# Performance work log

Measured on AMD Instinct MI355X. Metric: run time of the kernel, lower is better.

Reference implementation:

```python
"""Hybrid streaming-encoder trunk: DEPTH post-norm (DeepNorm) layers, each a single
mixer sub-layer made of three parallel head groups that read the same residual
stream through ONE combined input projection and write through ONE output
projection:
  A  gated linear attention (GLA, low-rank data-dependent decay, chunk-wise state)
  B  differential softmax attention (two maps, learned lambda, per-head RMSNorm)
  C  DSA-style sparse attention: lightweight relu indexer -> top-k key selection ->
     gathered latent (MLA / multi-query form) attention
Every branch output is multiplied by a SiLU gate path of its own width.
All mixing is chunk-causal with CHUNK = 64 (a frame sees its own chunk and all
earlier chunks). No positional encoding.
Inputs : x (BATCH, SEQ, D_MODEL) float32 plus per-layer parameters stacked on a
         leading DEPTH axis.
Output : (BATCH, SEQ, D_MODEL)
"""
import math
import jax, jax.numpy as jnp
from jax import lax

D_MODEL = 4096
BATCH = 1
SEQ = 16384
DEPTH = 4

CHUNK = 64
Q_BLOCK = 128
D_MIX = D_MODEL

GLA_HEADS = 4
GLA_DV = D_MIX // 2 // GLA_HEADS
GLA_DK = GLA_DV // 2
GLA_GATE_RANK = 16
GLA_TAU = 16.0

DIFF_HEADS = 4
DIFF_DV = D_MIX // 4 // DIFF_HEADS
DIFF_DQK = DIFF_DV // 2

SPA_HEADS = 8
SPA_DV = D_MIX // 4 // SPA_HEADS
SPA_LAT = 256
IDX_HEADS = 16
IDX_DIM = 64
IDX_TOPK_MAX = 256

LN_EPS = 1e-5
RMS_EPS = 1e-6

IN_WIDTHS = (
    GLA_HEADS * GLA_DK,
    GLA_HEADS * GLA_DK,
    GLA_HEADS * GLA_DV,
    GLA_GATE_RANK,
    GLA_HEADS * GLA_DV,
    DIFF_HEADS * 2 * DIFF_DQK,
    DIFF_HEADS * 2 * DIFF_DQK,
    DIFF_HEADS * DIFF_DV,
    DIFF_HEADS * DIFF_DV,
    SPA_HEADS * SPA_LAT,
    SPA_LAT,
    IDX_HEADS * IDX_DIM,
    IDX_DIM,
    IDX_HEADS,
    SPA_HEADS * SPA_DV,
)
N_IN = sum(IN_WIDTHS)


def _split_points():
    pts, acc = [], 0
    for w in IN_WIDTHS[:-1]:
        acc += w
        pts.append(acc)
    return pts


def _layernorm(x, g, b):
    xf = x.astype(jnp.float32)
    mu = jnp.mean(xf, axis=-1, keepdims=True)
    var = jnp.mean(jnp.square(xf - mu), axis=-1, keepdims=True)
    y = (xf - mu) * lax.rsqrt(var + LN_EPS) * g.astype(jnp.float32) + b.astype(jnp.float32)
    return y.astype(x.dtype)


def _rmsnorm(x, g):
    xf = x.astype(jnp.float32)
    y = xf * lax.rsqrt(jnp.mean(jnp.square(xf), axis=-1, keepdims=True) + RMS_EPS) * g.astype(jnp.float32)
    return y.astype(x.dtype)


def _to_blocks(t, nb):
    b = t.shape[0]
    return jnp.moveaxis(t.reshape(b, nb, Q_BLOCK, *t.shape[2:]), 1, 0)


def _gla(q, k, v, a_lr, w_gate2, b_gate, norm_g):
    """Chunk-causal GLA: every frame of chunk c reads the gated state after chunk c.
    S_t = diag(alpha_t) S_{t-1} + k_t v_t^T,  alpha_t = sigmoid(x W1 W2 + b)^(1/tau)."""
    f32 = jnp.float32
    bsz, s, _ = q.shape
    nc = s // CHUNK
    shp_k = (bsz, nc, CHUNK, GLA_HEADS, GLA_DK)
    q = q.astype(f32).reshape(shp_k) * (GLA_DK ** -0.5)
    k = k.astype(f32).reshape(shp_k)
    v = v.astype(f32).reshape(bsz, nc, CHUNK, GLA_HEADS, GLA_DV)
    z = (a_lr @ w_gate2 + b_gate).astype(f32)
    log_a = (jax.nn.log_sigmoid(z) / GLA_TAU).reshape(shp_k)
    cum = jnp.cumsum(log_a, axis=2)
    total = cum[:, :, -1]
    k_dec = k * jnp.exp(total[:, :, None] - cum)

    def step(state, inp):
        q_c, k_c, v_c, tot_c = inp
        state = jnp.exp(tot_c)[..., None] * state + jnp.einsum('bchk,bchv->bhkv', k_c, v_c)
        o_c = jnp.einsum('bchk,bhkv->bchv', q_c, state)
        return state, o_c

    xs = (jnp.moveaxis(q, 1, 0), jnp.moveaxis(k_dec, 1, 0), jnp.moveaxis(v, 1, 0), jnp.moveaxis(total, 1, 0))
    s0 = jnp.zeros((bsz, GLA_HEADS, GLA_DK, GLA_DV), f32)
    _, o = lax.scan(step, s0, xs)
    o = jnp.moveaxis(o, 0, 1).reshape(bsz, s, GLA_HEADS, GLA_DV)
    o = _rmsnorm(o, norm_g)
    return o.reshape(bsz, s, GLA_HEADS * GLA_DV)


def _diff_attn(q, k, v, lam_params, norm_g, lam_init):
    """Differential attention with block-causal chunk mask, 128-query blocks."""
    bsz, s, _ = q.shape
    nb = s // Q_BLOCK
    q = q.reshape(bsz, s, DIFF_HEADS, 2, DIFF_DQK)
    k = k.reshape(bsz, s, DIFF_HEADS, 2, DIFF_DQK)
    v = v.reshape(bsz, s, DIFF_HEADS, DIFF_DV)
    lp = lam_params.astype(jnp.float32)
    lam = jnp.exp(jnp.sum(lp[0] * lp[1])) - jnp.exp(jnp.sum(lp[2] * lp[3])) + lam_init
    k_chunk = jnp.arange(s) // CHUNK
    scale = DIFF_DQK ** -0.5

    def block(args):
        q_blk, i = args
        q_chunk = (i * Q_BLOCK + jnp.arange(Q_BLOCK)) // CHUNK
        mask = k_chunk[None, :] <= q_chunk[:, None]
        sc = jnp.einsum('bqhmd,bkhmd->bhmqk', q_blk, k).astype(jnp.float32) * scale
        p = jax.nn.softmax(jnp.where(mask, sc, -jnp.inf), axis=-1)
        a = p[:, :, 0] - lam * p[:, :, 1]
        return jnp.einsum('bhqk,bkhd->bqhd', a.astype(v.dtype), v)

    o = lax.map(block, (_to_blocks(q, nb), jnp.arange(nb)))
    o = jnp.moveaxis(o, 0, 1).reshape(bsz, s, DIFF_HEADS, DIFF_DV)
    o = _rmsnorm(o, norm_g) * (1.0 - lam_init)
    return o.reshape(bsz, s, DIFF_HEADS * DIFF_DV)


def _sparse_attn(q, c_kv, iq, ik, iw, kv_norm_g, ik_ln_g, ik_ln_b, w_uv):
    """Indexer I[t,s] = sum_h w[t,h] relu(q_idx[t,h].k_idx[s]); keep top-k chunk-admissible
    keys per query, gather their latent vectors, multi-query attention in latent space,
    per-head value up-projection."""
    bsz, s, _ = q.shape
    nb = s // Q_BLOCK
    topk = min(IDX_TOPK_MAX, s // 4)
    c = _rmsnorm(c_kv, kv_norm_g)
    ik = _layernorm(ik, ik_ln_g, ik_ln_b)
    q = q.reshape(bsz, s, SPA_HEADS, SPA_LAT)
    iq = iq.reshape(bsz, s, IDX_HEADS, IDX_DIM)
    iw = iw.astype(jnp.float32) * (IDX_HEADS ** -0.5)
    k_chunk = jnp.arange(s) // CHUNK

    def block(args):
        q_blk, iq_blk, iw_blk, i = args
        q_chunk = (i * Q_BLOCK + jnp.arange(Q_BLOCK)) // CHUNK
        admissible = k_chunk[None, :] <= q_chunk[:, None]
        rel = jax.nn.relu(jnp.einsum('bqhd,bsd->bqhs', iq_blk, ik).astype(jnp.float32)) * (IDX_DIM ** -0.5)
        score = jnp.einsum('bqhs,bqh->bqs', rel, iw_blk)
        score = jnp.where(admissible[None], score, -jnp.inf)
        _, idx = lax.top_k(score, topk)
        valid = k_chunk[idx] <= q_chunk[None, :, None]
        c_sel = jax.vmap(lambda cb, ib: cb[ib])(c, idx)
        sc = jnp.einsum('bqhd,bqkd->bqhk', q_blk, c_sel).astype(jnp.float32) * (SPA_LAT ** -0.5)
        p = jax.nn.softmax(jnp.where(valid[:, :, None, :], sc, -jnp.inf), axis=-1).astype(c.dtype)
        o_lat = jnp.einsum('bqhk,bqkd->bqhd', p, c_sel)
        return jnp.einsum('bqhd,hde->bqhe', o_lat, w_uv)

    o = lax.map(block, (_to_blocks(q, nb), _to_blocks(iq, nb), _to_blocks(iw, nb), jnp.arange(nb)))
    o = jnp.moveaxis(o, 0, 1)
    return o.reshape(bsz, s, SPA_HEADS * SPA_DV)


def setup_inputs(seed: int = 0) -> dict:
    key = jax.random.key(seed)
    ks = jax.random.split(key, 16)
    f32 = jnp.float32
    beta = (8.0 * DEPTH) ** -0.25
    nrm = lambda k, shp, sc: jax.random.normal(k, shp, f32) * sc
    return {
        "x": nrm(ks[0], (BATCH, SEQ, D_MODEL), 1.0),
        "w_in": nrm(ks[1], (DEPTH, D_MODEL, N_IN), D_MODEL ** -0.5),
        "w_out": nrm(ks[2], (DEPTH, D_MIX, D_MODEL), beta * D_MIX ** -0.5),
        "gla_w_gate2": nrm(ks[3], (DEPTH, GLA_GATE_RANK, GLA_HEADS * GLA_DK), GLA_GATE_RANK ** -0.5),
        "gla_b_gate": nrm(ks[4], (DEPTH, GLA_HEADS * GLA_DK), 0.1),
        "gla_norm_g": 1.0 + nrm(ks[5], (DEPTH, GLA_DV), 0.02),
        "diff_lambda": nrm(ks[6], (DEPTH, 4, DIFF_DQK), 0.1),
        "diff_norm_g": 1.0 + nrm(ks[7], (DEPTH, DIFF_DV), 0.02),
        "spa_kv_norm_g": 1.0 + nrm(ks[8], (DEPTH, SPA_LAT), 0.02),
        "spa_ik_ln_g": 1.0 + nrm(ks[9], (DEPTH, IDX_DIM), 0.02),
        "spa_ik_ln_b": nrm(ks[10], (DEPTH, IDX_DIM), 0.02),
        "spa_w_uv": nrm(ks[11], (DEPTH, SPA_HEADS, SPA_LAT, SPA_DV), SPA_LAT ** -0.5),
        "post_ln_g": 1.0 + nrm(ks[12], (DEPTH, D_MODEL), 0.02),
        "post_ln_b": nrm(ks[13], (DEPTH, D_MODEL), 0.02),
    }


def reference(x, w_in, w_out, gla_w_gate2, gla_b_gate, gla_norm_g, diff_lambda, diff_norm_g,
              spa_kv_norm_g, spa_ik_ln_g, spa_ik_ln_b, spa_w_uv, post_ln_g, post_ln_b):
    alpha = (2.0 * DEPTH) ** 0.25
    pts = _split_points()
    for l in range(DEPTH):
        h = x @ w_in[l]
        (aq, ak, av, aa, ag, bq, bk, bv, bg, cq, ckv, ciq, cik, ciw, cg) = jnp.split(h, pts, axis=-1)
        o_a = _gla(aq, ak, av, aa, gla_w_gate2[l], gla_b_gate[l], gla_norm_g[l])
        o_a = (o_a.astype(jnp.float32) * jax.nn.silu(ag.astype(jnp.float32))).astype(x.dtype)
        lam_init = 0.8 - 0.6 * math.exp(-0.3 * l)
        o_b = _diff_attn(bq, bk, bv, diff_lambda[l], diff_norm_g[l], lam_init)
        o_b = (o_b.astype(jnp.float32) * jax.nn.silu(bg.astype(jnp.float32))).astype(x.dtype)
        o_c = _sparse_attn(cq, ckv, ciq, cik, ciw, spa_kv_norm_g[l], spa_ik_ln_g[l], spa_ik_ln_b[l], spa_w_uv[l])
        o_c = (o_c.astype(jnp.float32) * jax.nn.silu(cg.astype(jnp.float32))).astype(x.dtype)
        y = jnp.concatenate([o_a, o_b, o_c], axis=-1) @ w_out[l]
        x = _layernorm(alpha * x + y, post_ln_g[l], post_ln_b[l])
    return x
```

## Files before the change

kernel.hip:

```cpp
#include <hip/hip_runtime.h>
#include <cstdio>
#include <cstdint>

#define GAS __attribute__((address_space(1)))
#define LAS __attribute__((address_space(3)))
typedef unsigned short bf16_t;
typedef short s16x4 __attribute__((ext_vector_type(4)));
typedef float f32x16 __attribute__((ext_vector_type(16)));
typedef unsigned u32x2 __attribute__((ext_vector_type(2)));
typedef GAS unsigned gu32;

__device__ __forceinline__ int hw_lane() { int r; asm volatile("v_mbcnt_lo_u32_b32 %0, -1, 0\n\tv_mbcnt_hi_u32_b32 %0, -1, %0" : "=v"(r)); return r; }

constexpr int SEQ = 16384, DM = 4096, DEPTH = 4, NIN = 14688, NPAD = 14848;
constexpr int CHUNK = 64, NCHUNK = SEQ / CHUNK;
constexpr int C_AQ = 0, C_AK = 1024, C_AV = 2048, C_AG = 4096, C_BQ = 6144, C_BK = 7168, C_BV = 8192, C_BG = 9216, C_CQ = 10240,
              C_CKV = 12288, C_CIQ = 12544, C_CG = 13568, C_CIK = 14592, C_AA = 14656, C_CIW = 14672;
__host__ __device__ __forceinline__ int srccol(int n) {
    if (n < 4096) return n;
    if (n < 6144) return n + 16;
    if (n < 13568) return n + 16;
    if (n < 14592) return n + 96;
    if (n < 14656) return n - 1008;
    if (n < 14672) return n - 10560;
// ... 645 lines not shown
    const int gw = F.vcu * NWAVES + F.wave, NGW = F.G * NWAVES, lane = lane_;
    float lam;
    { const float* lp = dlam + (size_t)l * 512;
      const float p0 = lp[lane] * lp[128 + lane] + lp[64 + lane] * lp[192 + lane];
      const float p1 = lp[256 + lane] * lp[384 + lane] + lp[320 + lane] * lp[448 + lane];
      lam = expf(wave_sum(p0)) - expf(wave_sum(p1)) + lam_init; }
    { const float* g = gla_g + (size_t)l * 512;
      const f32x4 ga = *(const f32x4*)(g + 8 * lane), gb = *(const f32x4*)(g + 8 * lane + 4);
      for (int u0 = gw; u0 < SEQ * 4; u0 += 2 * NGW) {
          f32x4 a[2], b[2]; u32x4 gr[2]; float ss[2];
#pragma unroll
          for (int k = 0; k < 2; ++k) { const int u = u0 + k * NGW, t = u >> 2, hd = u & 3;
              const float* src = B_OA(F) + (size_t)t * 2048 + hd * 512 + 8 * lane;
              a[k] = *(const f32x4*)src; b[k] = *(const f32x4*)(src + 4);
              gr[k] = *(const u32x4*)(B_H(F) + (size_t)t * NPAD + C_AG + hd * 512 + 8 * lane);
              ss[k] = (a[k][0] * a[k][0] + a[k][1] * a[k][1]) + (a[k][2] * a[k][2] + a[k][3] * a[k][3]) + (b[k][0] * b[k][0] + b[k][1] * b[k][1]) + (b[k][2] * b[k][2] + b[k][3] * b[k][3]); }
          wave_sum2(ss[0], ss[1]);
#pragma unroll
          for (int k = 0; k < 2; ++k) { const int u = u0 + k * NGW, t = u >> 2, hd = u & 3;
              const float rs = rsqrtf(ss[k] * (1.f / 512.f) + 1e-6f);
              u32x4 o;
              o.x = cvtpk_c(a[k][0] * rs * ga[0] * silu(bflo(gr[k].x)), a[k][1] * rs * ga[1] * silu(bfhi(gr[k].x)));
              o.y = cvtpk_c(a[k][2] * rs * ga[2] * silu(bflo(gr[k].y)), a[k][3] * rs * ga[3] * silu(bfhi(gr[k].y)));
              o.z = cvtpk_c(b[k][0] * rs * gb[0] * silu(bflo(gr[k].z)), b[k][1] * rs * gb[1] * silu(bfhi(gr[k].z)));
              o.w = cvtpk_c(b[k][2] * rs * gb[2] * silu(bflo(gr[k].w)), b[k][3] * rs * gb[3] * silu(bfhi(gr[k].w)));
              *(u32x4*)(B_O(F) + (size_t)t * DM + hd * 512 + 8 * lane) = o; }
      } }
    { const float* g = diff_g + (size_t)l * 256;
      const f32x4 g4 = *(const f32x4*)(g + 4 * lane); const float post = 1.f - lam_init;
      for (int u0 = gw; u0 < SEQ * 4; u0 += 2 * NGW) {
          f32x4 d[2]; u32x2 gr[2]; float ss[2];
#pragma unroll
          for (int k = 0; k < 2; ++k) { const int u = u0 + k * NGW, t = u >> 2, hd = u & 3;
              const float* src = B_OD(F) + (size_t)t * 2048 + hd * 512 + 4 * lane;
              const f32x4 a0 = *(const f32x4*)src, a1 = *(const f32x4*)(src + 256);
              gr[k] = *(const u32x2*)(B_H(F) + (size_t)t * NPAD + C_BG + hd * 256 + 4 * lane);
              d[k] = a0 - a1 * lam;
              ss[k] = (d[k][0] * d[k][0] + d[k][1] * d[k][1]) + (d[k][2] * d[k][2] + d[k][3] * d[k][3]); }
          wave_sum2(ss[0], ss[1]);
#pragma unroll
          for (int k = 0; k < 2; ++k) { const int u = u0 + k * NGW, t = u >> 2, hd = u & 3;
              const float rs = rsqrtf(ss[k] * (1.f / 256.f) + 1e-6f) * post;
              u32x2 o;
              o.x = cvtpk_c(d[k][0] * rs * g4[0] * silu(bflo(gr[k].x)), d[k][1] * rs * g4[1] * silu(bfhi(gr[k].x)));
              o.y = cvtpk_c(d[k][2] * rs * g4[2] * silu(bflo(gr[k].y)), d[k][3] * rs * g4[3] * silu(bfhi(gr[k].y)));
              *(u32x2*)(B_O(F) + (size_t)t * DM + 2048 + hd * 256 + 4 * lane) = o; }
      } }
}

__device__ __forceinline__ void ln_phase(Frame& F, int l, const float* ln_g, const float* ln_b, float* outp, bool dry) {
    int lane_ = hw_lane(); asm volatile("" : "+v"(lane_));
    const int gw = F.vcu * NWAVES + F.wave, NGW = F.G * NWAVES, lane = lane_;
    const float* g = ln_g + (size_t)l * DM; const float* b = ln_b + (size_t)l * DM;
    float* dst = dry ? B_OA(F) : ((l == DEPTH - 1) ? outp : B_XF(F));
    for (int t = gw; t < SEQ; t += NGW) {
        const f32x4* xr = (const f32x4*)(B_XF(F) + (size_t)t * DM) + lane;
        f32x4 v[16]; float s = 0.f;
#pragma unroll
        for (int j = 0; j < 16; ++j) { v[j] = xr[64 * j]; s += (v[j][0] + v[j][1]) + (v[j][2] + v[j][3]); }
        const float mean = wave_sum(s) * (1.f / DM); float s2 = 0.f;
#pragma unroll
        for (int j = 0; j < 16; ++j) { v[j] = v[j] - mean; s2 += (v[j][0] * v[j][0] + v[j][1] * v[j][1]) + (v[j][2] * v[j][2] + v[j][3] * v[j][3]); }
        const float rstd = rsqrtf(wave_sum(s2) * (1.f / DM) + 1e-5f);
        f32x4* orow = (f32x4*)(dst + (size_t)t * DM) + lane;
        u32x2* brow = (u32x2*)(B_XB(F) + (size_t)t * DM) + lane;
#pragma unroll
        for (int j = 0; j < 16; ++j) {
            const f32x4 gg = *((const f32x4*)g + lane + 64 * j), bb = *((const f32x4*)b + lane + 64 * j);
            const f32x4 y = v[j] * rstd * gg + bb;
            orow[64 * j] = y;
            u32x2 w; w.x = cvtpk_c(y[0], y[1]); w.y = cvtpk_c(y[2], y[3]); brow[64 * j] = w;
        }
    }
}
namespace gla {
constexpr int KD_ROW = 144, Q_ROW = 528, V_ROW = 144;
constexpr int L_KD = 0, L_Q = L_KD + 256 * KD_ROW, L_V = L_Q + 64 * Q_ROW, L_DEC = L_V + 128 * V_ROW, L_END = L_DEC + 1024;
}
static_assert(gla::L_END <= MISC_OFF, "GLA LDS map");
__device__ __forceinline__ void gla_unit(Frame& F, int unit) {
    using namespace gla;
    int tid_ = (F.wave * 64 + hw_lane()); asm volatile("" : "+v"(tid_));
    const int tid = tid_, lane = tid & 63, c16 = lane & 15, g = lane >> 4, wave = F.wave;
    const int head = unit >> 2, blk = unit & 3;
    const int dv0 = 128 * blk + 16 * wave;
    LAS unsigned char* lds = F.lds;
    f32x4 S[16];
#pragma unroll
    for (int T = 0; T < 16; ++T) S[T] = (f32x4){0.f, 0.f, 0.f, 0.f};
    const bf16_t* kd_g = B_KDT(F) + (size_t)head * 256 * 64 + (size_t)tid * 8;
    const bf16_t* q_g = B_H(F) + (size_t)(tid >> 5) * NPAD + C_AQ + head * 256 + (tid & 31) * 8;
    const bf16_t* v_g = B_VT(F) + ((size_t)head * 512 + 128 * blk) * 64 + (size_t)tid * 8;
    const float* d_g = B_DEC(F) + head * 256 + (tid & 63) * 4;
    const int kd_w = (tid >> 3) * KD_ROW + (tid & 7) * 16;
    const int q_w = (tid >> 5) * Q_ROW + (tid & 31) * 16;
    const int v_w = (tid >> 3) * V_ROW + (tid & 7) * 16;
    u32x4 skd[4], sq[4], sv[2]; f32x4 sd;
#define GLA_LOAD(c_) do { _Pragma("unroll") for (int i = 0; i < 4; ++i) skd[i] = *(const u32x4*)(kd_g + (size_t)(c_) * 1024 * 64 + i * 4096); \
        _Pragma("unroll") for (int i = 0; i < 4; ++i) sq[i] = *(const u32x4*)(q_g + (size_t)(64 * (c_) + 16 * i) * NPAD);                        \
        _Pragma("unroll") for (int i = 0; i < 2; ++i) sv[i] = *(const u32x4*)(v_g + (size_t)(c_) * 2048 * 64 + i * 4096);                        \
        if (tid < 64) sd = *(const f32x4*)(d_g + (size_t)(c_) * 1024); } while (0)
#define GLA_WRITE() do { _Pragma("unroll") for (int i = 0; i < 4; ++i) *(LAS u32x4*)(lds + L_KD + kd_w + i * 64 * KD_ROW) = skd[i];            \
        _Pragma("unroll") for (int i = 0; i < 4; ++i) *(LAS u32x4*)(lds + L_Q + q_w + i * 16 * Q_ROW) = sq[i];                                   \
        _Pragma("unroll") for (int i = 0; i < 2; ++i) *(LAS u32x4*)(lds + L_V + v_w + i * 64 * V_ROW) = sv[i];                                   \
        if (tid < 64) *(LAS f32x4*)(lds + L_DEC + tid * 16) = sd; } while (0)
    const int a_rd = L_KD + c16 * KD_ROW + 16 * g;
    const int b_rd = L_V + (16 * wave + c16) * V_ROW + 16 * g;
    const int q_rd = L_Q + c16 * Q_ROW + 8 * g;
    const int d_rd = L_DEC + 16 * g;
    float* o_l = B_OA(F) + (size_t)(4 * g) * 2048 + head * 512 + dv0 + c16;
    GLA_LOAD(0);
    __syncthreads();
    GLA_WRITE();
    for (int c = 0; c < NCHUNK; ++c) {
        __syncthreads();
        if (c + 1 < NCHUNK) GLA_LOAD(c + 1);
        const bf16x8 vb0 = *(const LAS bf16x8*)(lds + b_rd), vb1 = *(const LAS bf16x8*)(lds + b_rd + 64);
#pragma unroll
        for (int T4 = 0; T4 < 4; ++T4) {
            bf16x8 a[4][2]; f32x4 d4[4];
#pragma unroll
            for (int i = 0; i < 4; ++i) { const int T = 4 * T4 + i;
                a[i][0] = *(const LAS bf16x8*)(lds + a_rd + T * 16 * KD_ROW); a[i][1] = *(const LAS bf16x8*)(lds + a_rd + T * 16 * KD_ROW + 64);
                d4[i] = *(const LAS f32x4*)(lds + d_rd + 64 * T); }
#pragma unroll
            for (int i = 0; i < 4; ++i) { const int T = 4 * T4 + i;
                f32x4 acc = (f32x4){0.f, 0.f, 0.f, 0.f};
                acc = MFMA16(a[i][0], vb0, acc); acc = MFMA16(a[i][1], vb1, acc);
                S[T] = S[T] * d4[i] + acc; }
        }
        bf16x8 sb[8];
#pragma unroll
        for (int s = 0; s < 8; ++s) sb[s] = pack8f(S[2 * s][0], S[2 * s][1], S[2 * s][2], S[2 * s][3], S[2 * s + 1][0], S[2 * s + 1][1], S[2 * s + 1][2], S[2 * s + 1][3]);
#pragma unroll
        for (int tt = 0; tt < 4; ++tt) {
            u32x2 ql[8], qh[8];
#pragma unroll
            for (int s = 0; s < 8; ++s) { ql[s] = *(const LAS u32x2*)(lds + q_rd + tt * 16 * Q_ROW + 64 * s); qh[s] = *(const LAS u32x2*)(lds + q_rd + tt * 16 * Q_ROW + 64 * s + 32); }
            f32x4 acc = (f32x4){0.f, 0.f, 0.f, 0.f};
#pragma unroll
            for (int s = 0; s < 8; ++s) { const u32x4 aw = {ql[s].x, ql[s].y, qh[s].x, qh[s].y}; acc = MFMA16(__builtin_bit_cast(bf16x8, aw), sb[s], acc); }
            float* op = o_l + (size_t)(64 * c + 16 * tt) * 2048;
#pragma unroll
            for (int r = 0; r < 4; ++r) op[(size_t)r * 2048] = acc[r] * 0.0625f;
        }
        __syncthreads();
        if (c + 1 < NCHUNK) GLA_WRITE();
    }
#undef GLA_LOAD
#undef GLA_WRITE
}
__device__ __forceinline__ unsigned f2key(float s) { const unsigned b = __float_as_uint(s); return b ^ ((b >> 31) ? 0xFFFFFFFFu : 0x80000000u); }
__device__ __forceinline__ unsigned half_of(unsigned long long b, int hh) { return hh ? (unsigned)(b >> 32) : (unsigned)b; }
template <int EPL, int NB>
__device__ __forceinline__ void compactK(LAS unsigned* cv, int& cnt, unsigned& thr, int lane32, int hh) {
    unsigned k[EPL];
#pragma unroll
    for (int i = 0; i < EPL; ++i) { const int e = lane32 + 32 * i; const unsigned v = cv[e]; k[i] = (e < cnt) ? v : 0u; }
    unsigned T = 0u;
    for (int b = 31; b >= 32 - NB; --b) {
        const unsigned cand = T | (1u << b); int clo = 0, chi = 0;
#pragma unroll
        for (int i = 0; i < EPL; ++i) { const unsigned long long m = __ballot(k[i] >= cand); clo += __popc((unsigned)m); chi += __popc((unsigned)(m >> 32)); }
        if ((hh ? chi : clo) >= 256) T = cand;
        if (NB == 32 && clo == 256 && chi == 256) break;
    }
    const unsigned ltm = (1u << lane32) - 1u;
    int kept = 0;
#pragma unroll
    for (int i = 0; i < EPL; ++i) {
        const bool keep = (k[i] >= T) && (k[i] != 0u);
        const unsigned mk = half_of(__ballot(keep), hh);
        const int pos = kept + __popc(mk & ltm);
        if (keep) cv[pos] = k[i];
        kept += __popc(mk);
    }
    cnt = kept; thr = (NB == 32) ? T : (T ? T - 1u : 0u);
}
__device__ __forceinline__ int goff(int row, int ch) { return 512 * row + 16 * ((ch & 16) | ((ch & 15) ^ (((row & 3) << 2) | (((row >> 2) & 1) << 1)))); }

#ifndef SP_REPF
#define SP_REPF 1
#endif
#ifndef SP_REPB
#define SP_REPB 1
#endif
#ifndef SP_REPK
#define SP_REPK 1
#endif
#ifndef SP_REPX
#define SP_REPX 1
#endif
constexpr int SP_CAND = 0, SP_OL = 65536, SP_SEL = 131072, SP_END = SP_SEL + 8192;
static_assert(SP_END <= MISC_OFF, "sparse LDS map");
__device__ __forceinline__ void sparse_unit(Frame& F, int l, int unit) {
    int tid_ = (F.wave * 64 + hw_lane()); asm volatile("" : "+v"(tid_));
    const int tid = tid_, lane = tid & 63, wave = F.wave, r32 = lane & 31, hh = lane >> 5, c16 = lane & 15, g = lane >> 4;
    const int t0 = 16 * unit, tq0 = t0 + 2 * wave;
    const int N = 64 * ((t0 >> 6) + 1), nkb = N >> 5, ntile = (nkb + 7) >> 3;
    LAS unsigned char* reg = F.lds + SP_CAND + wave * 8192;
    LAS unsigned* cv = (LAS unsigned*)(reg + hh * 4096);
    LAS unsigned short* sel = (LAS unsigned short*)(F.lds + SP_SEL + wave * 1024);
    const bf16_t* H = B_H(F);
    int cnt = 0;
    {
        const int qq = (r32 >> 2) & 1, hd = (r32 & 3) + 4 * (r32 >> 3);
        bf16x8 A[4];
#pragma unroll
        for (int s = 0; s < 4; ++s) A[s] = *(const bf16x8*)(H + (size_t)(tq0 + qq) * NPAD + C_CIQ + hd * 64 + 16 * s + 8 * hh);
        float wv[16];
        { const bf16_t* wp = H + (size_t)(tq0 + hh) * NPAD + C_CIW;
          const bf16x8 w0 = *(const bf16x8*)wp, w1 = *(const bf16x8*)(wp + 8);
#pragma unroll
          for (int j = 0; j < 8; ++j) { wv[j] = bf2f((unsigned short)w0[j]) * 0.03125f; wv[8 + j] = bf2f((unsigned short)w1[j]) * 0.03125f; } }
        unsigned thr = 0u;
        const unsigned ltm = (1u << r32) - 1u;
        const bf16_t* kg = B_IKN(F) + (size_t)tid * 8;
        const int kw = SP_OL + (tid >> 3) * 128 + (((tid & 7) ^ ((tid >> 4) & 7)) * 16);
        int brd[4];
#pragma unroll
        for (int s = 0; s < 4; ++s) brd[s] = SP_OL + r32 * 128 + (((2 * s + hh) ^ ((r32 >> 1) & 7)) * 16);
        u32x4 stgA[4], stgB[4];
#define SP_KLOAD(st_, t_) do { _Pragma("unroll") for (int i = 0; i < 4; ++i) st_[i] = *(const u32x4*)(kg + (size_t)(t_) * 256 * 64 + i * 4096); } while (0)
#define SP_KWRITE(st_, b_) do { _Pragma("unroll") for (int i = 0; i < 4; ++i) *(LAS u32x4*)(F.lds + (b_) * 32768 + kw + i * 8192) = st_[i]; } while (0)
#define SP_TILE(tile_, b_) do {                                                                                                                  \
            { const bool full_ = __any(cnt > 640); if (lane == 0) F.MISC[16 + (b_) * 8 + wave] = full_ ? 1u : 0u; }                              \
            for (int rb_ = 0; rb_ < SP_REPB; ++rb_) __syncthreads();                                                                             \
            bool squeeze_ = __any(F.MISC[16 + (b_) * 8 + (lane & 7)] != 0u);                                                                     \
            const int nb_ = (nkb - 8 * (tile_)) < 8 ? (nkb - 8 * (tile_)) : 8;                                                                   \
            LAS unsigned char* tb_ = F.lds + (b_) * 32768;                                                                                       \
            for (int kb = 0; kb < nb_; kb += 2) {                                                                                                \
                if (squeeze_ || __any(cnt > 960)) { squeeze_ = false;                                                                            \
                    for (int rc_ = 0; rc_ < SP_REPK; ++rc_) compactK<32, 14>(cv, cnt, thr, r32, hh);                                             \
                    if (__any(cnt > 800)) compactK<32, 32>(cv, cnt, thr, r32, hh); }                                                             \
                float sc0 = 0.f, sc1 = 0.f;                                                                                                      \
                for (int rx_ = 0; rx_ < SP_REPX; ++rx_) {                                                                                        \
                bf16x8 B0[4], B1[4];                                                                                                             \
                _Pragma("unroll") for (int s = 0; s < 4; ++s) { B0[s] = *(const LAS bf16x8*)(tb_ + brd[s] + kb * 4096); B1[s] = *(const LAS bf16x8*)(tb_ + brd[s] + kb * 4096 + 4096); } \
                asm volatile("" : "+v"(B0[0]), "+v"(B0[1]), "+v"(B0[2]), "+v"(B0[3]), "+v"(B1[0]), "+v"(B1[1]), "+v"(B1[2]), "+v"(B1[3]));      \
                f32x16 acc0 = {}, acc1 = {};                                                                                                     \
                _Pragma("unroll") for (int s = 0; s < 4; ++s) { acc0 = MFMA32(A[s], B0[s], acc0); acc1 = MFMA32(A[s], B1[s], acc1); }            \
                { f32x2 s0_ = {0.f, 0.f}, s1_ = {0.f, 0.f};                                                                                      \
                _Pragma("unroll") for (int j = 0; j < 16; j += 2) { const int a0 = __float_as_int(acc0[j]), a1 = __float_as_int(acc0[j + 1]), b0 = __float_as_int(acc1[j]), b1 = __float_as_int(acc1[j + 1]); \
                    const f32x2 r0_ = {__int_as_float(a0 > 0 ? a0 : 0), __int_as_float(a1 > 0 ? a1 : 0)}, r1_ = {__int_as_float(b0 > 0 ? b0 : 0), __int_as_float(b1 > 0 ? b1 : 0)}; \
                    const f32x2 w_ = {wv[j], wv[j + 1]};                                                                                         \
                    s0_ = __builtin_elementwise_fma(r0_, w_, s0_); s1_ = __builtin_elementwise_fma(r1_, w_, s1_); }                               \
                sc0 = s0_[0] + s0_[1]; sc1 = s1_[0] + s1_[1]; }                                                                                  \
                asm volatile("" : "+v"(sc0), "+v"(sc1)); }                                                                                       \
                const unsigned ib_ = 16383u - (unsigned)(256 * (tile_) + 32 * kb + r32);                                                         \
                const unsigned key0 = (f2key(sc0) & 0xFFFFC000u) | ib_, key1 = (f2key(sc1) & 0xFFFFC000u) | (ib_ - 32u);                         \
                const bool f0 = key0 > thr, f1 = key1 > thr;                                                                                     \
                const unsigned m0 = half_of(__ballot(f0), hh), m1 = half_of(__ballot(f1), hh);                                                   \
                const int pos0 = cnt + __popc(m0 & ltm), pos1 = cnt + __popc(m0) + __popc(m1 & ltm);                                             \
                if (f0) cv[pos0] = key0;                                                                                                         \
                if (f1) cv[pos1] = key1;                                                                                                         \
                cnt += __popc(m0) + __popc(m1);                                                                                                  \
            } } while (0)
        SP_KLOAD(stgA, 0);
        SP_KWRITE(stgA, 0);
        __builtin_amdgcn_s_waitcnt(0x0F70);
        if (ntile > 1) SP_KLOAD(stgB, 1);
        for (int tile = 0; tile < ntile; tile += 2) {
            if (tile + 2 < ntile) SP_KLOAD(stgA, tile + 2);
            SP_TILE(tile, 0);
            if (tile + 1 >= ntile) break;
            SP_KWRITE(stgB, 1);
            if (tile + 3 < ntile) SP_KLOAD(stgB, tile + 3);
            SP_TILE(tile + 1, 1);
            if (tile + 2 < ntile) SP_KWRITE(stgA, 0);
        }
#undef SP_TILE
#undef SP_KLOAD
#undef SP_KWRITE
        if (__any(cnt > 256)) {
            compactK<32, 14>(cv, cnt, thr, r32, hh);
            if (__any(cnt > 512)) compactK<32, 32>(cv, cnt, thr, r32, hh); else compactK<16, 32>(cv, cnt, thr, r32, hh);
        }
#pragma unroll
        for (int i = 0; i < 8; ++i) { const int e = r32 + 32 * i; if (e < cnt) sel[hh * 256 + e] = (unsigned short)(16383u - (cv[e] & 0x3FFFu)); }
    }
    LDS_WAIT();
    __syncthreads();
    const int ns0 = __builtin_amdgcn_readlane(cnt, 0), ns1 = __builtin_amdgcn_readlane(cnt, 32);
    const int q4 = c16 >> 2, p4 = c16 & 3;
    const int trx = (q4 << 2) | ((g & 1) << 1);
    const unsigned gb = (unsigned)(uintptr_t)reg;
    unsigned tra[8];
#pragma unroll
    for (int c = 0; c < 8; ++c) tra[c] = gb + 512 * (4 * g + q4) + 8 * (p4 & 1) + 16 * ((2 * c + (p4 >> 1)) ^ trx);
    LAS unsigned short* ol = (LAS unsigned short*)(F.lds + SP_OL + wave * 8192);
#pragma unroll 1
    for (int qi = 0; qi < 2; ++qi) {
        const int tq = tq0 + qi, ns = qi ? ns1 : ns0;
        bf16x8 qf[8];
#pragma unroll
        for (int s = 0; s < 8; ++s) { bf16x8 z = {}; qf[s] = (c16 < 8) ? *(const bf16x8*)(H + (size_t)tq * NPAD + C_CQ + c16 * 256 + 32 * s + 8 * g) : z; }
        f32x4 Z[16];
#pragma unroll
        for (int c = 0; c < 16; ++c) Z[c] = (f32x4){0.f, 0.f, 0.f, 0.f};
        float m = -1e30f, ls = 0.f;
        const int nsb = (ns + 15) >> 4;
        u32x4 datA[8], datB[8];
#define SP_GATHER(d_, j_) do { const int e_ = 16 * (j_) + c16; const int idx_ = (e_ < ns) ? (int)sel[qi * 256 + e_] : 0;                        \
            const bf16_t* rp_ = B_CN(F) + (size_t)idx_ * 256 + 8 * g;                                                                            \
            _Pragma("unroll") for (int i = 0; i < 8; ++i) d_[i] = *(const u32x4*)(rp_ + 32 * i); } while (0)
#define SP_GWRITE(d_) do { _Pragma("unroll") for (int i = 0; i < 8; ++i) *(LAS u32x4*)(reg + goff(c16, 4 * i + g)) = d_[i]; } while (0)
#define TRRD(dst, a, off) asm volatile("ds_read_b64_tr_b16 %0, %1 offset:%2" : "=&v"(dst) : "v"(a), "i"(off) : "memory")
#define SP_QK(d_) do { st = (f32x4){0.f, 0.f, 0.f, 0.f};                                                                                         \
            _Pragma("unroll") for (int s = 0; s < 8; ++s) st = MFMA16(__builtin_bit_cast(bf16x8, d_[s]), qf[s], st); } while (0)
#define SP_STEP(j_) do {                                                                                                                         \
            float mloc = -__builtin_inff();                                                                                                      \
            _Pragma("unroll") for (int r = 0; r < 4; ++r) { const int e = 16 * (j_) + 4 * g + r; const float v = (e < ns) ? st[r] * 0.0625f : -__builtin_inff(); st[r] = v; mloc = fmaxf(mloc, v); } \
            mloc = xmax16(mloc); mloc = xmax32(mloc);                                                                                                      \
            const float mn = fmaxf(m, mloc), alpha = __expf(m - mn);                                                                             \
            float ps = 0.f;                                                                                                                      \
            _Pragma("unroll") for (int r = 0; r < 4; ++r) { const float p = __expf(st[r] - mn); st[r] = p; ps += p; }                            \
            ps = xsum16(ps); ps = xsum32(ps);                                                                                                            \
            ls = ls * alpha + ps; m = mn;                                                                                                        \
            const bf16x8 pa = pack8f(st[0], st[1], st[2], st[3], 0.f, 0.f, 0.f, 0.f);                                                            \
            if (__any(alpha < 1.f)) {                                                                                                            \
                float ar[4];                                                                                                                     \
                _Pragma("unroll") for (int r = 0; r < 4; ++r) ar[r] = bperm_f(4 * g + r, alpha);                                                  \
                _Pragma("unroll") for (int c = 0; c < 16; ++c) _Pragma("unroll") for (int r = 0; r < 4; ++r) Z[c][r] *= ar[r];                   \
            }                                                                                                                                    \
            _Pragma("unroll") for (int c = 0; c < 8; c += 2) {                                                                                   \
                s16x4 l0, l1, l2, l3;                                                                                                            \
                TRRD(l0, tra[c], 0); TRRD(l1, tra[c], 256); TRRD(l2, tra[c + 1], 0); TRRD(l3, tra[c + 1], 256);                                  \
                asm volatile("s_waitcnt lgkmcnt(0)" ::: "memory"); __builtin_amdgcn_sched_barrier(0);                                            \
                Z[c] = MFMA16(pa, ((bf16x8){l0[0], l0[1], l0[2], l0[3], 0, 0, 0, 0}), Z[c]);                                                     \
                Z[c + 8] = MFMA16(pa, ((bf16x8){l1[0], l1[1], l1[2], l1[3], 0, 0, 0, 0}), Z[c + 8]);                                             \
                Z[c + 1] = MFMA16(pa, ((bf16x8){l2[0], l2[1], l2[2], l2[3], 0, 0, 0, 0}), Z[c + 1]);                                             \
                Z[c + 9] = MFMA16(pa, ((bf16x8){l3[0], l3[1], l3[2], l3[3], 0, 0, 0, 0}), Z[c + 9]);                                             \
            } } while (0)
        f32x4 st;
        SP_GATHER(datA, 0);
        if (nsb > 1) SP_GATHER(datB, 1);
        for (int j = 0; j < nsb; j += 2) {
            SP_QK(datA); SP_GWRITE(datA);
            if (j + 2 < nsb) SP_GATHER(datA, j + 2);
            SP_STEP(j);
            if (j + 1 >= nsb) break;
            SP_QK(datB); SP_GWRITE(datB);
            if (j + 3 < nsb) SP_GATHER(datB, j + 3);
            SP_STEP(j + 1);
        }
#undef SP_QK
#undef SP_STEP
#undef TRRD
#undef SP_GATHER
#undef SP_GWRITE
        float inv[4];
#pragma unroll
        for (int r = 0; r < 4; ++r) inv[r] = 1.f / bperm_f(4 * g + r, ls);
        if (g < 2) {
#pragma unroll
            for (int c = 0; c < 16; ++c) {
                const int lat = 16 * c + c16;
#pragma unroll
                for (int r = 0; r < 4; ++r) ol[(qi * 8 + 4 * g + r) * 256 + lat] = (unsigned short)(cvtpk_c(Z[c][r] * inv[r], 0.f) & 0xffffu);
            }
        }
    }
    unsigned short gtv[8][4];
#pragma unroll
    for (int n = 0; n < 8; ++n)
#pragma unroll
        for (int r = 0; r < 4; ++r) gtv[n][r] = H[(size_t)(t0 + 4 * g + r) * NPAD + C_CG + wave * 128 + 16 * n + c16];
    LDS_WAIT();
    __syncthreads();
    {
        const int hd = wave;
        bf16x8 A[8];
#pragma unroll
        for (int s = 0; s < 8; ++s) A[s] = *(const LAS bf16x8*)(F.lds + SP_OL + (c16 >> 1) * 8192 + (((c16 & 1) * 8 + hd) * 256 + 32 * s + 8 * g) * 2);
        const bf16_t* wb = B_WUVT(F) + ((size_t)(l * 8 + hd) * 128 + c16) * 256 + 8 * g;
#pragma unroll 1
        for (int n4 = 0; n4 < 2; ++n4) {
            bf16x8 b[4][8];
#pragma unroll
            for (int n = 0; n < 4; ++n)
#pragma unroll
                for (int s = 0; s < 8; ++s) b[n][s] = *(const bf16x8*)(wb + (size_t)(4 * n4 + n) * 16 * 256 + 32 * s);
#pragma unroll
            for (int n = 0; n < 4; ++n) {
                f32x4 acc = (f32x4){0.f, 0.f, 0.f, 0.f};
#pragma unroll
                for (int s = 0; s < 8; ++s) acc = MFMA16(A[s], b[n][s], acc);
#pragma unroll
                for (int r = 0; r < 4; ++r) { const int t = t0 + 4 * g + r; const int col = hd * 128 + 16 * (4 * n4 + n) + c16;
                    const float gt = bf2f(n4 ? gtv[4 + n][r] : gtv[n][r]);
                    B_O(F)[(size_t)t * DM + 3072 + col] = (bf16_t)(cvtpk_c(acc[r] * silu(gt), 0.f) & 0xffffu); }
            }
        }
    }
}
namespace da2 {
constexpr int VB = 32768, KB0 = 98304, KBS = 16384;
constexpr float C2 = 0.08838834764831845f * 1.4426950408889634f;
static_assert(KB0 + 3 * KBS <= MISC_OFF, "da2 LDS map");
__device__ __forceinline__ void block(Frame& F, int id) {
    int tid_ = F.wave * 64 + hw_lane(); asm volatile("" : "+v"(tid_));
    const int tid = tid_, lane = tid & 63, c16 = lane & 15, g = lane >> 4, wave = F.wave;
    const int qb = 127 - (id >> 3), hm = id & 7, hd = hm >> 1, mp = hm & 1;
    const int P0 = 128 * qb, NT = 2 * qb + 2;
    const int cw = (P0 + 16 * wave) >> 6;
    const bf16_t* H = B_H(F);
    LAS unsigned char* lds = F.lds;
    bf16x8 qf[4];
#pragma unroll
    for (int s = 0; s < 4; ++s) qf[s] = *(const bf16x8*)(H + (size_t)(P0 + 16 * wave + c16) * NPAD + C_BQ + hd * 256 + mp * 128 + 32 * s + 8 * g);
    const bf16_t* Kb = H + C_BK + hd * 256 + mp * 128;
    const bf16_t* Vb = H + C_BV + hd * 256;
    int kofs[2], vofs[4];
#pragma unroll
    for (int i = 0; i < 2; ++i) { const int row = 8 * wave + 4 * i + (lane >> 4); kofs[i] = row * NPAD + 8 * ((lane & 15) ^ (row & 15)); }
#pragma unroll
    for (int i = 0; i < 4; ++i) { const int row = 8 * wave + 2 * i + (lane >> 5), sl = lane & 31; vofs[i] = row * NPAD + 8 * ((sl & 16) | ((sl & 15) ^ (((row & 3) << 2) | (((row >> 2) & 1) << 1)))); }
    int ksw[4];
#pragma unroll
    for (int s = 0; s < 4; ++s) ksw[s] = KB0 + c16 * 256 + (((4 * s + g) ^ c16) * 16);
    const int q4 = c16 >> 2, p4 = c16 & 3, trx = (q4 << 2) | ((g & 1) << 1);
    const unsigned lb = (unsigned)(uintptr_t)lds;
    unsigned tra[8];
#pragma unroll
    for (int c = 0; c < 8; ++c) { tra[c] = lb + 512 * (4 * g + q4) + 8 * (p4 & 1) + 16 * ((2 * c + (p4 >> 1)) ^ trx); }
    f32x4 O[16];
// ... 229 lines not shown
```

Before: 17.66 ms.

## Software-pipeline sparse indexer MFMA with relu-reduce and use DPP reductions in top-k compaction

The sparse-attention indexer loop is restructured so that each step's MFMA scores are interleaved (via sched barriers) with the relu/weighted reduction of the previous step's accumulators, and the LDS operand loads for the next step are issued early. The K tile staging drops to a single register buffer with the barrier moved into the step loop. compactK replaces its ballot/popcount radix search and compaction with DPP/permlane reductions and a prefix scan, and starts the bit search from the highest bit where the max key differs from the threshold. It also adds dry-run and repeat macros for probing. Together these aim to hide MFMA latency and cut top-k selection overhead, at the cost of more live registers and more complex synchronisation.

```diff
diff --git a/kernel.hip b/kernel.hip
--- a/kernel.hip
+++ b/kernel.hip
@@ -821,30 +821,52 @@
 }
 __device__ __forceinline__ unsigned f2key(float s) { const unsigned b = __float_as_uint(s); return b ^ ((b >> 31) ? 0xFFFFFFFFu : 0x80000000u); }
 __device__ __forceinline__ unsigned half_of(unsigned long long b, int hh) { return hh ? (unsigned)(b >> 32) : (unsigned)b; }
+#define SP_DPP(v_, ctrl_, rm_, bc_) ((unsigned)__builtin_amdgcn_update_dpp(0, (int)(v_), (ctrl_), (rm_), 0xF, (bc_)))
+__device__ __forceinline__ unsigned hsum32(unsigned v) {
+    v += SP_DPP(v, 0xB1, 0xF, true); v += SP_DPP(v, 0x4E, 0xF, true); v += SP_DPP(v, 0x141, 0xF, true); v += SP_DPP(v, 0x140, 0xF, true);
+    const auto r = __builtin_amdgcn_permlane16_swap(v, v, false, false); return r[0] + r[1]; }
+__device__ __forceinline__ unsigned hmax32(unsigned v) {
+    unsigned t;
+    t = SP_DPP(v, 0xB1, 0xF, true); v = v > t ? v : t; t = SP_DPP(v, 0x4E, 0xF, true); v = v > t ? v : t;
+    t = SP_DPP(v, 0x141, 0xF, true); v = v > t ? v : t; t = SP_DPP(v, 0x140, 0xF, true); v = v > t ? v : t;
+    const auto r = __builtin_amdgcn_permlane16_swap(v, v, false, false); return r[0] > r[1] ? r[0] : r[1]; }
+__device__ __forceinline__ unsigned hscan32(unsigned v) {
+    v += SP_DPP(v, 0x111, 0xF, true); v += SP_DPP(v, 0x112, 0xF, true); v += SP_DPP(v, 0x114, 0xF, true); v += SP_DPP(v, 0x118, 0xF, true);
+    v += SP_DPP(v, 0x142, 0xA, false);
+    return v; }
 template <int EPL, int NB>
 __device__ __forceinline__ void compactK(LAS unsigned* cv, int& cnt, unsigned& thr, int lane32, int hh) {
     unsigned k[EPL];
 #pragma unroll
     for (int i = 0; i < EPL; ++i) { const int e = lane32 + 32 * i; const unsigned v = cv[e]; k[i] = (e < cnt) ? v : 0u; }
-    unsigned T = 0u;
-    for (int b = 31; b >= 32 - NB; --b) {
-        const unsigned cand = T | (1u << b); int clo = 0, chi = 0;
-#pragma unroll
-        for (int i = 0; i < EPL; ++i) { const unsigned long long m = __ballot(k[i] >= cand); clo += __popc((unsigned)m); chi += __popc((unsigned)(m >> 32)); }
-        if ((hh ? chi : clo) >= 256) T = cand;
-        if (NB == 32 && clo == 256 && chi == 256) break;
-    }
-    const unsigned ltm = (1u << lane32) - 1u;
-    int kept = 0;
-#pragma unroll
-    for (int i = 0; i < EPL; ++i) {
-        const bool keep = (k[i] >= T) && (k[i] != 0u);
-        const unsigned mk = half_of(__ballot(keep), hh);
-        const int pos = kept + __popc(mk & ltm);
-        if (keep) cv[pos] = k[i];
-        kept += __popc(mk);
-    }
-    cnt = kept; thr = (NB == 32) ? T : (T ? T - 1u : 0u);
+    unsigned M = 0u;
+#pragma unroll
+    for (int i = 0; i < EPL; ++i) M = k[i] > M ? k[i] : M;
+    M = hmax32(M);
+    const bool big = cnt >= 256;
+    const unsigned x = M ^ thr;
+    const int hb = (big && x) ? 31 - __clz(x) : -1;
+    const int h0 = __builtin_amdgcn_readlane(hb, 0), h1 = __builtin_amdgcn_readlane(hb, 32);
+    const int b0 = h0 > h1 ? h0 : h1;
+    unsigned T = big ? (M & ~((2u << (b0 & 31)) - 1u)) : 0u;
+    for (int b = b0; b >= 32 - NB; --b) {
+        const unsigned cand = T | (1u << b);
+        unsigned c = 0u;
+#pragma unroll
+        for (int i = 0; i < EPL; ++i) c += (k[i] >= cand) ? 1u : 0u;
+        c = hsum32(c);
+        if (c >= 256u) T = cand;
+        if (NB == 32 && __all(c == 256u)) break;
+    }
+    unsigned n = 0u;
+#pragma unroll
+    for (int i = 0; i < EPL; ++i) n += ((k[i] >= T) && (k[i] != 0u)) ? 1u : 0u;
+    const unsigned inc = hscan32(n);
+    unsigned pos = inc - n;
+#pragma unroll
+    for (int i = 0; i < EPL; ++i) { const bool keep = (k[i] >= T) && (k[i] != 0u); if (keep) cv[pos] = k[i]; pos += keep ? 1u : 0u; }
+    const int t0 = __builtin_amdgcn_readlane((int)inc, 31), t1 = __builtin_amdgcn_readlane((int)inc, 63);
+    cnt = hh ? t1 : t0; thr = (NB == 32) ? T : (T ? T - 1u : 0u);
 }
 __device__ __forceinline__ int goff(int row, int ch) { return 512 * row + 16 * ((ch & 16) | ((ch & 15) ^ (((row & 3) << 2) | (((row >> 2) & 1) << 1)))); }
 
@@ -857,8 +879,14 @@
 #ifndef SP_REPK
 #define SP_REPK 1
 #endif
-#ifndef SP_REPX
-#define SP_REPX 1
+#ifndef SP_DRY
+#define SP_DRY 0
+#endif
+#ifndef SP_REPM
+#define SP_REPM 1
+#endif
+#ifndef SP_REPL
+#define SP_REPL 1
 #endif
 constexpr int SP_CAND = 0, SP_OL = 65536, SP_SEL = 131072, SP_END = SP_SEL + 8192;
 static_assert(SP_END <= MISC_OFF, "sparse LDS map");
@@ -889,58 +917,83 @@
         int brd[4];
 #pragma unroll
         for (int s = 0; s < 4; ++s) brd[s] = SP_OL + r32 * 128 + (((2 * s + hh) ^ ((r32 >> 1) & 7)) * 16);
-        u32x4 stgA[4], stgB[4];
-#define SP_KLOAD(st_, t_) do { _Pragma("unroll") for (int i = 0; i < 4; ++i) st_[i] = *(const u32x4*)(kg + (size_t)(t_) * 256 * 64 + i * 4096); } while (0)
-#define SP_KWRITE(st_, b_) do { _Pragma("unroll") for (int i = 0; i < 4; ++i) *(LAS u32x4*)(F.lds + (b_) * 32768 + kw + i * 8192) = st_[i]; } while (0)
-#define SP_TILE(tile_, b_) do {                                                                                                                  \
-            { const bool full_ = __any(cnt > 640); if (lane == 0) F.MISC[16 + (b_) * 8 + wave] = full_ ? 1u : 0u; }                              \
-            for (int rb_ = 0; rb_ < SP_REPB; ++rb_) __syncthreads();                                                                             \
-            bool squeeze_ = __any(F.MISC[16 + (b_) * 8 + (lane & 7)] != 0u);                                                                     \
-            const int nb_ = (nkb - 8 * (tile_)) < 8 ? (nkb - 8 * (tile_)) : 8;                                                                   \
-            LAS unsigned char* tb_ = F.lds + (b_) * 32768;                                                                                       \
-            for (int kb = 0; kb < nb_; kb += 2) {                                                                                                \
-                if (squeeze_ || __any(cnt > 960)) { squeeze_ = false;                                                                            \
-                    for (int rc_ = 0; rc_ < SP_REPK; ++rc_) compactK<32, 14>(cv, cnt, thr, r32, hh);                                             \
-                    if (__any(cnt > 800)) compactK<32, 32>(cv, cnt, thr, r32, hh); }                                                             \
-                float sc0 = 0.f, sc1 = 0.f;                                                                                                      \
-                for (int rx_ = 0; rx_ < SP_REPX; ++rx_) {                                                                                        \
-                bf16x8 B0[4], B1[4];                                                                                                             \
-                _Pragma("unroll") for (int s = 0; s < 4; ++s) { B0[s] = *(const LAS bf16x8*)(tb_ + brd[s] + kb * 4096); B1[s] = *(const LAS bf16x8*)(tb_ + brd[s] + kb * 4096 + 4096); } \
-                asm volatile("" : "+v"(B0[0]), "+v"(B0[1]), "+v"(B0[2]), "+v"(B0[3]), "+v"(B1[0]), "+v"(B1[1]), "+v"(B1[2]), "+v"(B1[3]));      \
-                f32x16 acc0 = {}, acc1 = {};                                                                                                     \
-                _Pragma("unroll") for (int s = 0; s < 4; ++s) { acc0 = MFMA32(A[s], B0[s], acc0); acc1 = MFMA32(A[s], B1[s], acc1); }            \
-                { f32x2 s0_ = {0.f, 0.f}, s1_ = {0.f, 0.f};                                                                                      \
-                _Pragma("unroll") for (int j = 0; j < 16; j += 2) { const int a0 = __float_as_int(acc0[j]), a1 = __float_as_int(acc0[j + 1]), b0 = __float_as_int(acc1[j]), b1 = __float_as_int(acc1[j + 1]); \
-                    const f32x2 r0_ = {__int_as_float(a0 > 0 ? a0 : 0), __int_as_float(a1 > 0 ? a1 : 0)}, r1_ = {__int_as_float(b0 > 0 ? b0 : 0), __int_as_float(b1 > 0 ? b1 : 0)}; \
-                    const f32x2 w_ = {wv[j], wv[j + 1]};                                                                                         \
-                    s0_ = __builtin_elementwise_fma(r0_, w_, s0_); s1_ = __builtin_elementwise_fma(r1_, w_, s1_); }                               \
-                sc0 = s0_[0] + s0_[1]; sc1 = s1_[0] + s1_[1]; }                                                                                  \
-                asm volatile("" : "+v"(sc0), "+v"(sc1)); }                                                                                       \
-                const unsigned ib_ = 16383u - (unsigned)(256 * (tile_) + 32 * kb + r32);                                                         \
-                const unsigned key0 = (f2key(sc0) & 0xFFFFC000u) | ib_, key1 = (f2key(sc1) & 0xFFFFC000u) | (ib_ - 32u);                         \
-                const bool f0 = key0 > thr, f1 = key1 > thr;                                                                                     \
-                const unsigned m0 = half_of(__ballot(f0), hh), m1 = half_of(__ballot(f1), hh);                                                   \
-                const int pos0 = cnt + __popc(m0 & ltm), pos1 = cnt + __popc(m0) + __popc(m1 & ltm);                                             \
-                if (f0) cv[pos0] = key0;                                                                                                         \
-                if (f1) cv[pos1] = key1;                                                                                                         \
-                cnt += __popc(m0) + __popc(m1);                                                                                                  \
-            } } while (0)
-        SP_KLOAD(stgA, 0);
-        SP_KWRITE(stgA, 0);
+        u32x4 stg[4];
+        bf16x8 B0[4], B1[4];
+        f32x16 aX0 = {}, aX1 = {}, aY0 = {}, aY1 = {};
+        const f32x16 zz = {};
+        float sc0 = 0.f, sc1 = 0.f;
+        bool squeeze_ = false;
+#define SP_KLOAD(t_) do { _Pragma("unroll") for (int i = 0; i < 4; ++i) stg[i] = *(const u32x4*)(kg + (size_t)(t_) * 256 * 64 + i * 4096); } while (0)
+#define SP_KWRITE(b_) do { _Pragma("unroll") for (int i = 0; i < 4; ++i) *(LAS u32x4*)(F.lds + (b_) * 32768 + kw + i * 8192) = stg[i]; } while (0)
+#define SP_L(nx_) do { LAS unsigned char* tb_ = F.lds + (((nx_) >> 2) & 1) * 32768 + ((nx_) & 3) * 8192;                                        \
+            _Pragma("unroll") for (int s = 0; s < 4; ++s) { B0[s] = *(const LAS bf16x8*)(tb_ + brd[s]); B1[s] = *(const LAS bf16x8*)(tb_ + brd[s] + 4096); } } while (0)
+#define SP_FMAC(acc_, x_, w_) asm("v_fmac_f32 %0, %1, %2" : "+v"(acc_) : "v"(x_), "v"(w_))
+#define SP_RJ(P0, P1, j) do { const int a0 = __float_as_int(P0[j]), a1 = __float_as_int(P0[(j) + 1]), b0 = __float_as_int(P1[j]), b1 = __float_as_int(P1[(j) + 1]);    \
+            const float ra0 = __int_as_float(a0 > 0 ? a0 : 0), ra1 = __int_as_float(a1 > 0 ? a1 : 0), rb0 = __int_as_float(b0 > 0 ? b0 : 0), rb1 = __int_as_float(b1 > 0 ? b1 : 0); \
+            SP_FMAC(s0a, ra0, wv[j]); SP_FMAC(s1a, rb0, wv[j]); SP_FMAC(s0b, ra1, wv[(j) + 1]); SP_FMAC(s1b, rb1, wv[(j) + 1]); } while (0)
+#define SP_MR(N0, N1, P0, P1) do {                                                                                                               \
+            float s0a = 0.f, s0b = 0.f, s1a = 0.f, s1b = 0.f;                                                                                    \
+            _Pragma("unroll") for (int s = 0; s < 4; ++s) {                                                                                      \
+                N0 = MFMA32(A[s], B0[s], s ? N0 : zz); __builtin_amdgcn_sched_barrier(0);                                                        \
+                SP_RJ(P0, P1, 4 * s); __builtin_amdgcn_sched_barrier(0);                                                                         \
+                N1 = MFMA32(A[s], B1[s], s ? N1 : zz); __builtin_amdgcn_sched_barrier(0);                                                        \
+                SP_RJ(P0, P1, 4 * s + 2); __builtin_amdgcn_sched_barrier(0); }                                                                   \
+            sc0 = s0a + s0b; sc1 = s1a + s1b;                                                                                                    \
+            asm volatile("" : "+v"(sc0), "+v"(sc1));                                                                                             \
+        } while (0)
+#define SP_INS(pk_) do {                                                                                                                         \
+            if (squeeze_ || __any(cnt > 960)) { squeeze_ = false;                                                                                \
+                for (int rc_ = 0; rc_ < SP_REPK; ++rc_) compactK<32, 14>(cv, cnt, thr, r32, hh);                                                 \
+                if (__any(cnt > 800)) compactK<32, 32>(cv, cnt, thr, r32, hh); }                                                                 \
+            const unsigned ib_ = 16383u - (unsigned)((pk_) + r32);                                                                               \
+            const unsigned key0 = (f2key(sc0) & 0xFFFFC000u) | ib_, key1 = (f2key(sc1) & 0xFFFFC000u) | (ib_ - 32u);                             \
+            const bool f0 = key0 > thr, f1 = key1 > thr;                                                                                         \
+            const unsigned m0 = half_of(__ballot(f0), hh), m1 = half_of(__ballot(f1), hh);                                                       \
+            const int pos0 = cnt + __popc(m0 & ltm), pos1 = cnt + __popc(m0) + __popc(m1 & ltm);                                                 \
+            if (f0) cv[pos0] = key0;                                                                                                             \
+            if (f1) cv[pos1] = key1;                                                                                                             \
+            cnt += __popc(m0) + __popc(m1);                                                                                                      \
+        } while (0)
+        const int ns = nkb >> 1;
+#pragma unroll 1
+        for (int pass_ = 0; pass_ <= SP_DRY; ++pass_) {
+        const bool real_ = pass_ == SP_DRY;
+        if (SP_DRY) __syncthreads();
+        SP_KLOAD(0);
+        SP_KWRITE(0);
         __builtin_amdgcn_s_waitcnt(0x0F70);
-        if (ntile > 1) SP_KLOAD(stgB, 1);
-        for (int tile = 0; tile < ntile; tile += 2) {
-            if (tile + 2 < ntile) SP_KLOAD(stgA, tile + 2);
-            SP_TILE(tile, 0);
-            if (tile + 1 >= ntile) break;
-            SP_KWRITE(stgB, 1);
-            if (tile + 3 < ntile) SP_KLOAD(stgB, tile + 3);
-            SP_TILE(tile + 1, 1);
-            if (tile + 2 < ntile) SP_KWRITE(stgA, 0);
-        }
-#undef SP_TILE
+        __syncthreads();
+        if (ntile > 1) SP_KLOAD(1);
+        SP_L(0);
+#pragma unroll 1
+        for (int st = 0; st <= ns; st += 2) {
+            for (int rm_ = 0; rm_ < SP_REPM; ++rm_) SP_MR(aX0, aX1, aY0, aY1);
+            if (st + 1 < ns) for (int rl_ = 0; rl_ < SP_REPL; ++rl_) SP_L(st + 1);
+            if (st > 0 && real_) SP_INS(64 * (st - 1));
+            if (st + 1 > ns) break;
+            for (int rm_ = 0; rm_ < SP_REPM; ++rm_) SP_MR(aY0, aY1, aX0, aX1);
+            if (st + 2 < ns) {
+                const int nx = st + 2;
+                if ((nx & 3) == 0) {
+                    const int T = nx >> 2, b_ = T & 1;
+                    SP_KWRITE(b_);
+                    { const bool full_ = __any(cnt > 640); if (lane == 0) F.MISC[16 + b_ * 8 + wave] = full_ ? 1u : 0u; }
+                    for (int rb_ = 0; rb_ < SP_REPB; ++rb_) __syncthreads();
+                    squeeze_ = __any(F.MISC[16 + b_ * 8 + (lane & 7)] != 0u);
+                    if (T + 1 < ntile) SP_KLOAD(T + 1);
+                }
+                for (int rl_ = 0; rl_ < SP_REPL; ++rl_) SP_L(nx);
+            }
+            if (real_) SP_INS(64 * st);
+        }
+        }
 #undef SP_KLOAD
 #undef SP_KWRITE
+#undef SP_L
+#undef SP_MR
+#undef SP_RJ
+#undef SP_FMAC
+#undef SP_INS
         if (__any(cnt > 256)) {
             compactK<32, 14>(cv, cnt, thr, r32, hh);
             if (__any(cnt > 512)) compactK<32, 32>(cv, cnt, thr, r32, hh); else compactK<16, 32>(cv, cnt, thr, r32, hh);
```

Result: no change. 17.39 ms (-1.5%).
